# Optimization experiments

Measured on AMD Instinct MI355X. Metric: run time of the kernel, lower is better.

## Reference

```python
import jax, jax.numpy as jnp
from jax import lax

D_MODEL = 1024
BATCH = 8
SEQ = 2048
DEPTH = 2
DEC_BATCH = 128
DEC_SEQ = 8

N_HEADS_A = 8
HEAD_DK = 128
HEAD_DV = 128
D_QK = N_HEADS_A * HEAD_DK
D_VA = N_HEADS_A * HEAD_DV
D_CONV = 2 * D_QK + D_VA
CONV_W = 4
DELTA_CHUNK = 64
MLP_CHUNK = 128
N_GROUPS_B = 8
D_B = 1024
GROUP_DIM_B = D_B // N_GROUPS_B
D_FF = ((8 * D_MODEL // 3 + 255) // 256) * 256
SPLIT_POINTS = (D_CONV,
                D_CONV + D_VA,
                D_CONV + D_VA + N_HEADS_A,
                D_CONV + D_VA + 2 * N_HEADS_A,
                D_CONV + D_VA + 2 * N_HEADS_A + 2 * D_B)
D_IN = D_CONV + D_VA + 2 * N_HEADS_A + 2 * D_B + 2 * D_MODEL


def rms_norm(x, w, eps=1e-6):
    xf = x.astype(jnp.float32)
    y = xf * lax.rsqrt(jnp.mean(jnp.square(xf), axis=-1, keepdims=True) + eps)
    return (y * w.astype(jnp.float32)).astype(x.dtype)


def layer_norm(x, w, b, eps=1e-5):
    xf = x.astype(jnp.float32)
    xc = xf - jnp.mean(xf, axis=-1, keepdims=True)
    var = jnp.mean(jnp.square(xc), axis=-1, keepdims=True)
    return (xc * lax.rsqrt(var + eps) * w.astype(jnp.float32) + b.astype(jnp.float32)).astype(x.dtype)


def l2_normalize(x, eps=1e-6):
    xf = x.astype(jnp.float32)
    return xf * lax.rsqrt(jnp.sum(jnp.square(xf), axis=-1, keepdims=True) + eps)


def causal_short_conv(x, buf, w):
    t = x.shape[1]
    xp = jnp.concatenate([buf.astype(x.dtype), x], axis=1)
    y = sum(w[i] * xp[:, i:i + t] for i in range(CONV_W))
    return jax.nn.silu(y), xp[:, -(CONV_W - 1):]


def gated_delta_chunked(q, k, v, g, beta, s0):
    n, t, h, dk = q.shape
    dv = v.shape[-1]
    c = min(DELTA_CHUNK, t)
    pad = (-t) % c
    n_c = (t + pad) // c

    def prep(arr):
        arr = jnp.pad(arr, [(0, 0), (0, pad)] + [(0, 0)] * (arr.ndim - 2))
        arr = arr.reshape((n, n_c, c, h) + arr.shape[3:])
        return jnp.swapaxes(jnp.swapaxes(arr, 0, 1), 2, 3)

    q = prep(q * HEAD_DK ** -0.5)
    k = prep(k)
    v = prep(v)
    g = prep(g)
    beta = prep(beta)
    gc = jnp.cumsum(g, axis=-1)
    idx = jnp.arange(c)
    causal = idx[:, None] >= idx[None, :]
    strict = idx[:, None] > idx[None, :]
    decay = jnp.exp(jnp.where(causal, gc[..., :, None] - gc[..., None, :], -jnp.inf))
    k_beta = k * beta[..., None]
    a_mat = jnp.where(strict, jnp.einsum('mnhik,mnhjk->mnhij', k_beta, k) * decay, 0.0)
    rhs = jnp.concatenate([v * beta[..., None], k_beta * jnp.exp(gc)[..., None]], axis=-1)
    sol = lax.linalg.triangular_solve(a_mat + jnp.eye(c, dtype=jnp.float32), rhs,
                                      left_side=True, lower=True, unit_diagonal=True)
    u, w = sol[..., :dv], sol[..., dv:]
    qk = jnp.einsum('mnhik,mnhjk->mnhij', q, k) * decay

    def step(s, inp):
        q_c, k_c, u_c, w_c, g_c, qk_c = inp
        v_new = u_c - jnp.einsum('nhck,nhkv->nhcv', w_c, s)
        o_c = (jnp.einsum('nhck,nhkv->nhcv', q_c * jnp.exp(g_c)[..., None], s)
               + jnp.einsum('nhij,nhjv->nhiv', qk_c, v_new))
        g_last = g_c[..., -1:]
        s = (s * jnp.exp(g_last)[..., None]
             + jnp.einsum('nhck,nhcv->nhkv', k_c * jnp.exp(g_last - g_c)[..., None], v_new))
        return s, o_c

    s_final, o = lax.scan(step, s0, (q, k, u, w, gc, qk))
    o = jnp.swapaxes(jnp.swapaxes(o, 2, 3), 0, 1).reshape(n, n_c * c, h, dv)[:, :t]
    return o, s_final


def delta_branch(qkv, z, a, b, conv_buf, s0, conv_w, a_log, dt_bias, norm_w):
    n, t, _ = qkv.shape
    qkv_c, new_buf = causal_short_conv(qkv, conv_buf, conv_w)
    q, k, v = jnp.split(qkv_c, [D_QK, 2 * D_QK], axis=-1)
    q = l2_normalize(q.reshape(n, t, N_HEADS_A, HEAD_DK))
    k = l2_normalize(k.reshape(n, t, N_HEADS_A, HEAD_DK))
    v = v.reshape(n, t, N_HEADS_A, HEAD_DV).astype(jnp.float32)
    g = -jnp.exp(a_log.astype(jnp.float32)) * jax.nn.softplus(a.astype(jnp.float32) + dt_bias.astype(jnp.float32))
    beta = jax.nn.sigmoid(b.astype(jnp.float32))
    o, s_new = gated_delta_chunked(q, k, v, g, beta, s0.astype(jnp.float32))
    o = rms_norm(o, norm_w) * jax.nn.silu(z.reshape(n, t, N_HEADS_A, HEAD_DV).astype(jnp.float32))
    return o.reshape(n, t, D_VA).astype(qkv.dtype), new_buf, s_new.astype(s0.dtype)


def chunk_mlp_branch(uv, ln_w, ln_b, w_spatial, b_spatial):
    n, t, _ = uv.shape
    u, v = jnp.split(jax.nn.gelu(uv, approximate=False), 2, axis=-1)
    v = layer_norm(v, ln_w, ln_b)
    c = min(MLP_CHUNK, t)
    pad = (-t) % c
    n_c = (t + pad) // c
    vc = jnp.pad(v, [(0, 0), (0, pad), (0, 0)]).reshape(n, n_c, c, N_GROUPS_B, GROUP_DIM_B)
    idx = jnp.arange(c)
    ws = jnp.where(idx[:, None] >= idx[None, :], w_spatial[:, :c, :c], 0.0)
    mixed = (jnp.einsum('gij,nmjgd->nmigd', ws, vc)
             + jnp.swapaxes(b_spatial[:, :c], 0, 1)[:, :, None])
    mixed = mixed.reshape(n, n_c * c, D_B)[:, :t]
    last_start = ((t - 1) // MLP_CHUNK) * MLP_CHUNK
    return u * mixed, v[:, last_start:]


def trunk_layer(x, conv_buf, s0, norm_pre_mix, w_in, conv_w, a_log, dt_bias, delta_norm_w,
                sgu_ln_w, sgu_ln_b, w_spatial, b_spatial, w_proj_a, w_proj_b, w_out,
                norm_post_mix, norm_pre_ffn, w_ffn_in, w_ffn_out, norm_post_ffn):
    h = rms_norm(x, norm_pre_mix)
    proj = jnp.einsum('btd,de->bte', h, w_in)
    qkv, z, a, b, uv, gates = jnp.split(proj, SPLIT_POINTS, axis=-1)
    o_a, new_buf, s_new = delta_branch(qkv, z, a, b, conv_buf, s0, conv_w, a_log, dt_bias, delta_norm_w)
    o_b, v_rows = chunk_mlp_branch(uv, sgu_ln_w, sgu_ln_b, w_spatial, b_spatial)
    g_a, g_b = jnp.split(gates, 2, axis=-1)
    merged = (jax.nn.sigmoid(g_a) * jnp.einsum('bte,ed->btd', o_a, w_proj_a)
              + jax.nn.sigmoid(g_b) * jnp.einsum('bte,ed->btd', o_b, w_proj_b))
    x = x + rms_norm(jnp.einsum('btd,de->bte', merged, w_out), norm_post_mix)
    h = rms_norm(x, norm_pre_ffn)
    gate, up = jnp.split(jnp.einsum('btd,df->btf', h, w_ffn_in), 2, axis=-1)
    x = x + rms_norm(jnp.einsum('btf,fd->btd', jax.nn.silu(gate) * up, w_ffn_out), norm_post_ffn)
    return x, s_new, new_buf, v_rows


def setup_inputs(seed: int = 0) -> dict:
    key = jax.random.key(seed)
    ks = jax.random.split(key, 24)
    f32 = jnp.float32

    def nrm(k, shape, scale):
        return jax.random.normal(k, shape, f32) * scale

    def gain(k, shape):
        return 1.0 + 0.05 * jax.random.normal(k, shape, f32)

    dt = jax.random.uniform(ks[8], (DEPTH, N_HEADS_A), f32, 0.001, 0.1)
    return {
        "x_prompt": nrm(ks[0], (BATCH, SEQ, D_MODEL), 1.0),
        "x_sample": nrm(ks[1], (DEC_BATCH, DEC_SEQ, D_MODEL), 1.0),
        "state_delta": nrm(ks[2], (DEPTH, DEC_BATCH, N_HEADS_A, HEAD_DK, HEAD_DV), 0.1),
        "state_conv": nrm(ks[3], (DEPTH, DEC_BATCH, CONV_W - 1, D_CONV), 1.0),
        "norm_pre_mix": gain(ks[4], (DEPTH, D_MODEL)),
        "w_in": nrm(ks[5], (DEPTH, D_MODEL, D_IN), D_MODEL ** -0.5),
        "conv_w": nrm(ks[6], (DEPTH, CONV_W, D_CONV), CONV_W ** -0.5),
        "a_log": jnp.log(jax.random.uniform(ks[7], (DEPTH, N_HEADS_A), f32, 1.0, 16.0)),
        "dt_bias": jnp.log(jnp.expm1(dt)),
        "delta_norm_w": gain(ks[9], (DEPTH, HEAD_DV)),
        "sgu_ln_w": gain(ks[10], (DEPTH, D_B)),
        "sgu_ln_b": nrm(ks[11], (DEPTH, D_B), 0.02),
        "w_spatial": nrm(ks[12], (DEPTH, N_GROUPS_B, MLP_CHUNK, MLP_CHUNK), MLP_CHUNK ** -0.5),
        "b_spatial": 1.0 + 0.1 * jax.random.normal(ks[13], (DEPTH, N_GROUPS_B, MLP_CHUNK), f32),
        "w_proj_a": nrm(ks[14], (DEPTH, D_VA, D_MODEL), D_VA ** -0.5),
        "w_proj_b": nrm(ks[15], (DEPTH, D_B, D_MODEL), D_B ** -0.5),
        "w_out": nrm(ks[16], (DEPTH, D_MODEL, D_MODEL), D_MODEL ** -0.5),
        "norm_post_mix": gain(ks[17], (DEPTH, D_MODEL)),
        "norm_pre_ffn": gain(ks[18], (DEPTH, D_MODEL)),
        "w_ffn_in": nrm(ks[19], (DEPTH, D_MODEL, 2 * D_FF), D_MODEL ** -0.5),
        "w_ffn_out": nrm(ks[20], (DEPTH, D_FF, D_MODEL), D_FF ** -0.5),
        "norm_post_ffn": gain(ks[21], (DEPTH, D_MODEL)),
    }


def reference(x_prompt, x_sample, state_delta, state_conv, norm_pre_mix, w_in, conv_w, a_log,
              dt_bias, delta_norm_w, sgu_ln_w, sgu_ln_b, w_spatial, b_spatial, w_proj_a, w_proj_b,
              w_out, norm_post_mix, norm_pre_ffn, w_ffn_in, w_ffn_out, norm_post_ffn):
    y_p, y_s = x_prompt, x_sample
    conv0 = jnp.zeros((BATCH, CONV_W - 1, D_CONV), x_prompt.dtype)
    s_zero = jnp.zeros((BATCH, N_HEADS_A, HEAD_DK, HEAD_DV), state_delta.dtype)
    sd_p, sc_p, cv_p, sd_s, sc_s, cv_s = [], [], [], [], [], []
    for l in range(DEPTH):
        p = dict(norm_pre_mix=norm_pre_mix[l], w_in=w_in[l], conv_w=conv_w[l], a_log=a_log[l],
                 dt_bias=dt_bias[l], delta_norm_w=delta_norm_w[l], sgu_ln_w=sgu_ln_w[l],
                 sgu_ln_b=sgu_ln_b[l], w_spatial=w_spatial[l], b_spatial=b_spatial[l],
                 w_proj_a=w_proj_a[l], w_proj_b=w_proj_b[l], w_out=w_out[l],
                 norm_post_mix=norm_post_mix[l], norm_pre_ffn=norm_pre_ffn[l],
                 w_ffn_in=w_ffn_in[l], w_ffn_out=w_ffn_out[l], norm_post_ffn=norm_post_ffn[l])
        y_p, s_new, buf_new, v_rows = trunk_layer(y_p, conv0, s_zero, **p)
        sd_p.append(s_new)
        sc_p.append(buf_new)
        cv_p.append(v_rows)
        y_s, s_new, buf_new, v_rows = trunk_layer(y_s, state_conv[l], state_delta[l], **p)
        sd_s.append(s_new)
        sc_s.append(buf_new)
        cv_s.append(v_rows)
    return (y_p, y_s, jnp.stack(sd_p), jnp.stack(sc_p), jnp.stack(cv_p),
            jnp.stack(sd_s), jnp.stack(sc_s), jnp.stack(cv_s))
```

## Files before the change

### kernel.hip

```cpp
#include <hip/hip_runtime.h>
#include <hip/hip_cooperative_groups.h>
#include <cstdio>
#include <cstdint>
namespace cg = cooperative_groups;

#ifndef MK_ONE_LAUNCH
#define MK_ONE_LAUNCH 1
#endif

constexpr int NWAVES = 8;
constexpr int DM = 1024, NB = 8, SEQ = 2048, DEPTH = 2, NS = 128, TS_ = 8, NH = 8, HD = 128, DCONV = 3072, DB = 1024, DFF = 2816, DIN = 8208;
constexpr int TP = NB * SEQ, TSM = NS * TS_, TT = TP + TSM;
constexpr size_t O_YP = 0, O_YS = (size_t)TP * DM, O_SDP = O_YS + (size_t)TSM * DM, O_SCP = O_SDP + (size_t)DEPTH * NB * NH * HD * HD,
                 O_CVP = O_SCP + (size_t)DEPTH * NB * 3 * DCONV, O_SDS = O_CVP + (size_t)DEPTH * NB * 128 * DB, O_SCS = O_SDS + (size_t)DEPTH * NS * NH * HD * HD,
                 O_CVS = O_SCS + (size_t)DEPTH * NS * 3 * DCONV, O_END = O_CVS + (size_t)DEPTH * NS * TS_ * DB;
constexpr size_t MiB = 1u << 20;
constexpr int LD_OAB = 2112, LD_PAB = 2112;
constexpr size_t WS_CTL = 0, WS_AB = 1 * MiB, WS_RSTD = 3 * MiB, WS_EG = 3 * MiB + 512 * 1024, WS_W = 4 * MiB, W_LAYER = 41 * MiB;
constexpr size_t W_IN = 0, W_PAB = 17 * MiB, W_OUT = 21 * MiB + 256 * 1024, W_FIN = 23 * MiB + 512 * 1024, W_FOUT = 35 * MiB + 256 * 1024, W_SP = 40 * MiB + 768 * 1024;
constexpr size_t WS_A = 86 * MiB, WS_C = 188 * MiB, WS_D = 222 * MiB, WS_E = 290 * MiB, WS_REC = 358 * MiB, WS_QKVS = 502 * MiB, WS_END = 508 * MiB;
constexpr size_t WS_QKVRAW = WS_A, WS_ORAW = WS_A, WS_H = WS_A, WS_Z = WS_C, WS_MERGED = WS_C, WS_UV = WS_D, WS_Y = WS_D, WS_GT = WS_E,
                 WS_XB = WS_REC, WS_OAB = WS_A;
constexpr int REC_BYTES = 73728, R_WN = 0, R_QG = 16384, R_KGT = 32768, R_QK = 49152, R_U = 57344, REC_FRAG_BYTES = 57344;
constexpr int LDS_BYTES = 163840;
// ... 233 lines not shown
            if constexpr (SP2) {
            PG8_LDB(B0, 0, 0); PG8_LDB(B1, 0, 1); PG8_SCHED; PG8_LDA(At, 0, 0); PG8_STAGE(PG8_SA(1, 1), a1 + hstepA, voffA);
            PG8_WAIT_V(8); PG8_WAIT_L(0); PG8_BAR; if (cur.qm & 1) PG8_MMA(0, 0, At, B0); if (cur.qm & 2) PG8_MMA(0, 1, At, B1); PG8_BAR; PG8_SCHED;
            PG8_LDA(At, 0, 1); PG8_STAGE(PG8_SB(0, 0), b2, voffB); PG8_STAGE(PG8_SB(0, 1), b2 + hstepB, voffB); PG8_STAGE(PG8_SA(0, 0), a2, voffA);
            PG8_WAIT_V(8); PG8_WAIT_L(0); PG8_BAR; if (cur.qm & 4) PG8_MMA(1, 0, At, B0); if (cur.qm & 8) PG8_MMA(1, 1, At, B1); PG8_BAR; PG8_SCHED;
            PG8_LDB(B0, 1, 0); PG8_LDB(B1, 1, 1); PG8_SCHED; PG8_LDA(At, 1, 0); PG8_STAGE(PG8_SA(0, 1), a2 + hstepA, voffA);
            PG8_WAIT_V(8); PG8_WAIT_L(0); PG8_BAR; if (cur.qm & 1) PG8_MMA(0, 0, At, B0); if (cur.qm & 2) PG8_MMA(0, 1, At, B1); PG8_BAR; PG8_SCHED;
            PG8_LDA(At, 1, 1); PG8_STAGE(PG8_SB(1, 0), b3, voffB); PG8_STAGE(PG8_SB(1, 1), b3 + hstepB, voffB); PG8_STAGE(PG8_SA(1, 0), a3, voffA);
            PG8_WAIT_V(8); PG8_WAIT_L(0); PG8_BAR; if (cur.qm & 4) PG8_MMA(1, 0, At, B0); if (cur.qm & 8) PG8_MMA(1, 1, At, B1); PG8_BAR; PG8_SCHED;
            } else {
            PG8_LDB(B0, 0, 0); PG8_SCHED; PG8_LDA(At, 0, 0); PG8_STAGE(PG8_SA(1, 1), a1 + hstepA, voffA);
            PG8_WAIT_L(8); PG8_BAR; PG8_WAIT_L(0); PG8_MMA(0, 0, At, B0); PG8_BAR; PG8_SCHED;
            PG8_LDB(B1, 0, 1); PG8_STAGE(PG8_SB(0, 0), b2, voffB);
            PG8_BAR; PG8_WAIT_L(0); PG8_MMA(0, 1, At, B1); PG8_BAR;
            PG8_LDA(At, 0, 1); PG8_STAGE(PG8_SA(0, 0), a2, voffA);
            PG8_BAR; PG8_WAIT_L(0); PG8_MMA(1, 0, At, B0); PG8_BAR; PG8_SCHED;
            PG8_STAGE(PG8_SB(0, 1), b2 + hstepB, voffB);
            PG8_WAIT_V(6); PG8_BAR; PG8_MMA(1, 1, At, B1); PG8_BAR;
            PG8_LDB(B0, 1, 0); PG8_SCHED; PG8_LDA(At, 1, 0); PG8_STAGE(PG8_SA(0, 1), a2 + hstepA, voffA);
            PG8_WAIT_L(8); PG8_BAR; PG8_WAIT_L(0); PG8_MMA(0, 0, At, B0); PG8_BAR; PG8_SCHED;
            PG8_LDB(B1, 1, 1); PG8_STAGE(PG8_SB(1, 0), b3, voffB);
            PG8_BAR; PG8_WAIT_L(0); PG8_MMA(0, 1, At, B1); PG8_BAR;
            PG8_LDA(At, 1, 1); PG8_STAGE(PG8_SA(1, 0), a3, voffA);
            PG8_BAR; PG8_WAIT_L(0); PG8_MMA(1, 0, At, B0); PG8_BAR; PG8_SCHED;
            PG8_STAGE(PG8_SB(1, 1), b3 + hstepB, voffB);
            PG8_WAIT_V(6); PG8_BAR; PG8_MMA(1, 1, At, B1); PG8_BAR;
            }
        }
        if constexpr (ALIGN_EPI) { if (wr == 0) PG8_BAR; }
        if constexpr (!Epi::AFTER_DRAIN) { E(acc, cur, wr, wc, fr, fq); S.done(cur); }
        if (!has_next) break;
#pragma unroll
        for (int a = 0; a < 2; ++a)
#pragma unroll
            for (int b = 0; b < 2; ++b)
#pragma unroll
                for (int m = 0; m < 4; ++m)
#pragma unroll
                    for (int n = 0; n < 2; ++n) acc[a][b][m][n] = (f32x4){0.f, 0.f, 0.f, 0.f};
        cur = nxt; cA = nA; cB = nB; ++ui;
        if constexpr (ALIGN_EPI) { if (wr == 1) PG8_BAR; }
    }
    PG8_WAIT_V(0);
    if constexpr (!ALIGN_EPI) { if (wr == 0) PG8_BAR; }
    PG8_BAR;
#undef PG8_SA
#undef PG8_SB
#undef PG8_STAGE
#undef PG8_LDA
#undef PG8_LDB
#undef PG8_MMA
#undef PG8_WAIT_V
#undef PG8_WAIT_L
#undef PG8_BAR
#undef PG8_SCHED
}
}


#define LAS __attribute__((address_space(3)))
#define DI __device__ __forceinline__
typedef unsigned short bf16;
typedef unsigned v4u __attribute__((ext_vector_type(4)));
typedef unsigned v2u __attribute__((ext_vector_type(2)));
typedef float f32x4 __attribute__((ext_vector_type(4)));
#define LDS_WAIT() asm volatile("s_waitcnt lgkmcnt(0)" ::: "memory")

typedef __bf16 bfv2_ __attribute__((ext_vector_type(2)));
typedef float f32v2_ __attribute__((ext_vector_type(2)));
DI unsigned pk2(float lo, float hi) { return __builtin_bit_cast(unsigned, __builtin_convertvector((f32v2_){lo, hi}, bfv2_)); }
DI unsigned f2bf(float f) { unsigned u = __builtin_bit_cast(unsigned, f); return (u + 0x7fffu + ((u >> 16) & 1u)) >> 16; }
DI unsigned pk2s(float lo, float hi) { return f2bf(lo) | (f2bf(hi) << 16); }
DI float bflo(unsigned w) { return __uint_as_float(w << 16); }
DI float bfhi(unsigned w) { return __uint_as_float(w & 0xffff0000u); }
template <int K> DI float shx(float v) {
    if constexpr (K < 32) return __builtin_bit_cast(float, __builtin_amdgcn_ds_swizzle(__builtin_bit_cast(int, v), (K << 10) | 0x1f));
    else return __shfl_xor(v, 32);
}
DI float wave_sum(float v) {
    v += shx<1>(v); v += shx<2>(v); v += shx<4>(v); v += shx<8>(v); v += shx<16>(v); v += shx<32>(v);
    return v;
}
template <int N, int K> DI void wave_sum_step(float (&v)[N]) { float t[N];
#pragma unroll
    for (int i = 0; i < N; ++i) t[i] = shx<K>(v[i]);
#pragma unroll
    for (int i = 0; i < N; ++i) v[i] += t[i]; }
template <int N> DI void wave_sum_n(float (&v)[N]) {
    wave_sum_step<N, 1>(v); wave_sum_step<N, 2>(v); wave_sum_step<N, 4>(v); wave_sum_step<N, 8>(v); wave_sum_step<N, 16>(v); wave_sum_step<N, 32>(v);
}
DI float sigmoidf_(float x) { return __builtin_amdgcn_rcpf(1.0f + __expf(-x)); }
DI float siluf_(float x) { return x * __builtin_amdgcn_rcpf(1.0f + __expf(-x)); }
DI float rsq_(float x) { return __builtin_amdgcn_rsqf(x); }
DI float softplus_(float x) { const float y = __expf(x); return (y < 0.03f) ? y * (1.0f - y * (0.5f - y * (0.33333333f - 0.25f * y))) : __logf(1.0f + y); }

struct Args { const float* in[22]; float* out; unsigned char* ws; int ph_lo, ph_hi; };
struct KIn {
    DI const float* operator[](int k) const { auto kp = __builtin_amdgcn_kernarg_segment_ptr(); asm volatile("" : "+s"(kp));
        return ((const float* const __attribute__((address_space(4)))*)kp)[k]; }
};
struct Frame { LAS unsigned char* lds; int tid, lane, wave, G, bid; KIn in; float* out; unsigned char* ws; };

struct TrDesc { const float* W; const float* scale; bf16* WT; int ldsrc, k0, c0, ldk, n0, koff; };
DI void tr_load(const TrDesc& d, float (&wv_)[32], float (&sc_)[32], int lane) {
#pragma unroll
    for (int i = 0; i < 32; ++i) { const int kk = 2 * i + (lane >> 5); wv_[i] = d.W[(size_t)(d.k0 + kk) * d.ldsrc + d.c0 + (lane & 31)]; sc_[i] = d.scale ? d.scale[d.k0 + kk] : 1.0f; }
}
DI void tr_store(const TrDesc& d, const float (&wv_)[32], const float (&sc_)[32], LAS float* scr, int lane) {
#pragma unroll
    for (int i = 0; i < 32; ++i) { const int kk = 2 * i + (lane >> 5); scr[kk * 33 + (lane & 31)] = wv_[i] * sc_[i]; }
    LDS_WAIT(); asm volatile("" ::: "memory");
    const int c = lane & 7;
#pragma unroll
    for (int j = 0; j < 4; ++j) { const int n = (lane >> 3) + 8 * j; const LAS float* s = scr + (8 * c) * 33 + n;
        v4u o; o.x = pk2(s[0 * 33], s[1 * 33]); o.y = pk2(s[2 * 33], s[3 * 33]); o.z = pk2(s[4 * 33], s[5 * 33]); o.w = pk2(s[6 * 33], s[7 * 33]);
        *(v4u*)(d.WT + (size_t)(d.n0 + n) * d.ldk + d.koff + d.k0 + 8 * c) = o; }
    LDS_WAIT(); asm volatile("" ::: "memory");
}
constexpr int I_IN = 16 * 256, I_P = 16 * 32, I_FI = 16 * 176, I_FO = 44 * 32, I_L = I_IN + 3 * I_P + I_FI + I_FO, WT_CM = 3072;
DI TrDesc tr_decode(Frame& F, int it) {
    const int l = it / I_L; int r = it % I_L; unsigned char* wl = F.ws + WS_W + (size_t)l * W_LAYER; TrDesc d;
    if (r < I_IN) { const int kb = r / 256, nb = r % 256, n0 = 32 * nb, c0 = n0 + (n0 >= 4096 ? 16 : 0);
        d = TrDesc{F.in[5] + (size_t)l * DM * DIN, F.in[4] + l * DM, (bf16*)(wl + W_IN), DIN, 64 * kb, c0, DM, n0, 0}; return d; } r -= I_IN;
    if (r < I_P) { const int kb = r / 32, nb = r % 32; d = TrDesc{F.in[14] + (size_t)l * DM * DM, nullptr, (bf16*)(wl + W_PAB), DM, 64 * kb, 32 * nb, LD_PAB, 32 * nb, 0}; return d; } r -= I_P;
    if (r < I_P) { const int kb = r / 32, nb = r % 32; d = TrDesc{F.in[15] + (size_t)l * DM * DM, nullptr, (bf16*)(wl + W_PAB), DM, 64 * kb, 32 * nb, LD_PAB, 32 * nb, 1024}; return d; } r -= I_P;
    if (r < I_P) { const int kb = r / 32, nb = r % 32; d = TrDesc{F.in[16] + (size_t)l * DM * DM, nullptr, (bf16*)(wl + W_OUT), DM, 64 * kb, 32 * nb, DM, 32 * nb, 0}; return d; } r -= I_P;
    if (r < I_FI) { const int kb = r / 176, nb = r % 176, n0 = 32 * nb, p = n0 / 256, j = n0 % 256, c0 = (j < 128) ? 128 * p + j : DFF + 128 * p + (j - 128);
        d = TrDesc{F.in[19] + (size_t)l * DM * 2 * DFF, F.in[18] + l * DM, (bf16*)(wl + W_FIN), 2 * DFF, 64 * kb, c0, DM, n0, 0}; return d; } r -= I_FI;
    { const int kb = r / 32, nb = r % 32; d = TrDesc{F.in[20] + (size_t)l * DFF * DM, nullptr, (bf16*)(wl + W_FOUT), DM, 64 * kb, 32 * nb, DFF, 32 * nb, 0}; return d; }
}
DI void tr_range(Frame& F, int first, int last, int idx, int cnt) {
    LAS float* scr = (LAS float*)(F.lds + F.wave * 16384);
    const int it0 = first + idx;
    if (it0 < last) {
        float wa[32], sa[32], wb[32], sb[32];
        TrDesc d0 = tr_decode(F, it0); tr_load(d0, wa, sa, F.lane);
#pragma unroll 1
        for (int it = it0; it < last; it += cnt) {
            const bool hn = it + cnt < last;
            TrDesc d1 = d0; if (hn) { d1 = tr_decode(F, it + cnt); tr_load(d1, wb, sb, F.lane); }
            tr_store(d0, wa, sa, scr, F.lane);
            d0 = d1;
#pragma unroll
            for (int i = 0; i < 32; ++i) { wa[i] = wb[i]; sa[i] = sb[i]; }
        }
    }
}
DI void p0_weights(Frame& F) {
    tr_range(F, 0, I_L, F.bid * NWAVES + F.wave, F.G * NWAVES);
    for (int i = F.bid * 512 + F.tid; i < DEPTH * NH * 128 * 128; i += F.G * 512) { const int l = i >> 17, rem = i & 131071, ii = (rem >> 7) & 127, jj = rem & 127;
        ((bf16*)(F.ws + WS_W + (size_t)l * W_LAYER + W_SP))[rem] = (bf16)((jj <= ii) ? f2bf(F.in[12][i]) : 0u); }
}

DI void load_wab_lds(Frame& F, int lab) {
    __syncthreads();
    LAS float* wab = (LAS float*)F.lds;
    { const float* wp = F.in[5] + (size_t)lab * DM * DIN + 4096; const float* nw = F.in[4] + lab * DM; float a_[32], b_[32];
#pragma unroll
      for (int j = 0; j < 32; ++j) { const int i = F.tid + j * (NWAVES * 64), c = i & 15, k = i >> 4; a_[j] = wp[(size_t)k * DIN + c]; b_[j] = nw[k]; }
#pragma unroll
      for (int j = 0; j < 32; ++j) { const int i = F.tid + j * (NWAVES * 64), c = i & 15, k = i >> 4; wab[c * DM + k] = a_[j] * b_[j]; } }
    __syncthreads();
}
constexpr int RB = 4;
DI void rowprep(Frame& F, const f32x4 (&v)[RB][4], const int (&row)[RB], const bool (&ok)[RB], int lab) {
    float s[RB];
#pragma unroll
    for (int k = 0; k < RB; ++k) { s[k] = 0.f;
#pragma unroll
        for (int j = 0; j < 4; ++j) s[k] += (v[k][j].x * v[k][j].x + v[k][j].y * v[k][j].y) + (v[k][j].z * v[k][j].z + v[k][j].w * v[k][j].w); }
    wave_sum_n<RB>(s);
    float rstd[RB];
#pragma unroll
    for (int k = 0; k < RB; ++k) { rstd[k] = rsq_(s[k] * (1.0f / DM) + 1e-6f);
        if (ok[k]) {
            v2u* xb = (v2u*)((bf16*)(F.ws + WS_XB) + (size_t)row[k] * DM) + F.lane;
#pragma unroll
            for (int j = 0; j < 4; ++j) { const f32x4 t = v[k][j] * rstd[k]; v2u o; o.x = pk2(t.x, t.y); o.y = pk2(t.z, t.w); xb[64 * j] = o; } } }
    (void)lab;
}
DI void ab_pass(Frame& F, int lab) {
    const int gw = F.bid * NWAVES + F.wave, NGW = F.G * NWAVES, lane = F.lane;
    const LAS f32x4* wab = (const LAS f32x4*)F.lds;
    const bool b5 = lane & 32, b4 = lane & 16, b3 = lane & 8, b2 = lane & 4;
    const int cq = lane >> 2; const float dtb = F.in[8][lab * NH + (cq & 7)], alg = F.in[7][lab * NH + (cq & 7)];
    asm volatile("s_waitcnt vmcnt(0)" ::: "memory");
    const bf16* xbp = (const bf16*)(F.ws + WS_XB);
    v4u c0, c1, n0 = (v4u){0u, 0u, 0u, 0u}, n1 = n0;
    if (gw < TT) { const v4u* xp = (const v4u*)(xbp + (size_t)gw * DM) + lane * 2; n0 = xp[0]; n1 = xp[1]; }
#pragma unroll 1
    for (int row = gw; row < TT; row += NGW) {
        c0 = n0; c1 = n1;
        if (row + NGW < TT) { const v4u* xp = (const v4u*)(xbp + (size_t)(row + NGW) * DM) + lane * 2; n0 = xp[0]; n1 = xp[1]; }
        float x[16];
#pragma unroll
        for (int e = 0; e < 4; ++e) { x[2 * e] = bflo(c0[e]); x[2 * e + 1] = bfhi(c0[e]); x[8 + 2 * e] = bflo(c1[e]); x[8 + 2 * e + 1] = bfhi(c1[e]); }
        float p[16];
#pragma unroll
        for (int c = 0; c < 16; ++c) { p[c] = 0.f;
#pragma unroll
            for (int j = 0; j < 4; ++j) { const f32x4 w = wab[c * (DM / 4) + lane * 4 + j]; p[c] += (x[4 * j] * w.x + x[4 * j + 1] * w.y) + (x[4 * j + 2] * w.z + x[4 * j + 3] * w.w); }
            if ((c & 3) == 3) asm volatile("" ::: "memory"); }
        float q[8], r4[4], s2[2], t1;
#pragma unroll
        for (int i = 0; i < 8; ++i) { const float snd = b5 ? p[i] : p[8 + i], kp = b5 ? p[8 + i] : p[i]; q[i] = kp + shx<32>(snd); }
#pragma unroll
        for (int i = 0; i < 4; ++i) { const float snd = b4 ? q[i] : q[4 + i], kp = b4 ? q[4 + i] : q[i]; r4[i] = kp + shx<16>(snd); }
#pragma unroll
        for (int i = 0; i < 2; ++i) { const float snd = b3 ? r4[i] : r4[2 + i], kp = b3 ? r4[2 + i] : r4[i]; s2[i] = kp + shx<8>(snd); }
        { const float snd = b2 ? s2[0] : s2[1], kp = b2 ? s2[1] : s2[0]; t1 = kp + shx<4>(snd); }
        t1 += shx<2>(t1); t1 += shx<1>(t1);
        if ((lane & 3) == 0) { float rr_;
            if (cq < 8) { const float xx = t1 + dtb; const float sp = (xx > 20.f) ? xx : softplus_(xx); rr_ = -__expf(alg) * sp; } else rr_ = sigmoidf_(t1);
            ((float*)(F.ws + WS_AB))[(size_t)row * 16 + cq] = rr_; }
    }
}
DI void p0_rows(Frame& F) {
    load_wab_lds(F, 0);
    const int gw = F.bid * NWAVES + F.wave, NGW = F.G * NWAVES;
    for (int base = gw; base < TT; base += NGW * RB) {
        f32x4 v[RB][4]; int row[RB]; bool ok[RB];
#pragma unroll
        for (int k = 0; k < RB; ++k) { const int r = base + k * NGW; ok[k] = r < TT; row[k] = ok[k] ? r : base;
            const float* xr = (row[k] < TP) ? F.in[0] + (size_t)row[k] * DM : F.in[1] + (size_t)(row[k] - TP) * DM;
#pragma unroll
            for (int j = 0; j < 4; ++j) v[k][j] = ((const f32x4*)xr)[F.lane + 64 * j]; }
        rowprep(F, v, row, ok, 0);
    }
    ab_pass(F, 0);
}
DI void rows_residual(Frame& F, const bf16* Y, const float* w, bool x_from_in, bool fin, int lab) {
    if (!fin && lab >= 0) load_wab_lds(F, lab);
    const int gw = F.bid * NWAVES + F.wave, NGW = F.G * NWAVES;
    f32x4 ww[4];
#pragma unroll
    for (int j = 0; j < 4; ++j) ww[j] = ((const f32x4*)w)[F.lane + 64 * j];
    for (int base = gw; base < TT; base += NGW * RB) {
        f32x4 x[RB][4]; int row[RB]; bool ok[RB]; float s[RB];
        {
            f32x4 y[RB][4];
#pragma unroll
            for (int k = 0; k < RB; ++k) { const int r = base + k * NGW; ok[k] = r < TT; row[k] = ok[k] ? r : base;
                const float* xr = x_from_in ? ((row[k] < TP) ? F.in[0] + (size_t)row[k] * DM : F.in[1] + (size_t)(row[k] - TP) * DM) : F.out + (size_t)row[k] * DM;
                s[k] = 0.f;
#pragma unroll
                for (int j = 0; j < 4; ++j) { const v2u yw = ((const v2u*)(Y + (size_t)row[k] * DM))[F.lane + 64 * j]; y[k][j] = (f32x4){bflo(yw.x), bfhi(yw.x), bflo(yw.y), bfhi(yw.y)}; x[k][j] = ((const f32x4*)xr)[F.lane + 64 * j];
                    s[k] += (y[k][j].x * y[k][j].x + y[k][j].y * y[k][j].y) + (y[k][j].z * y[k][j].z + y[k][j].w * y[k][j].w); } }
            wave_sum_n<RB>(s);
#pragma unroll
            for (int k = 0; k < RB; ++k) { const float ry = rsq_(s[k] * (1.0f / DM) + 1e-6f);
#pragma unroll
                for (int j = 0; j < 4; ++j) { x[k][j] = x[k][j] + y[k][j] * ry * ww[j]; if (ok[k]) ((f32x4*)(F.out + (size_t)row[k] * DM))[F.lane + 64 * j] = x[k][j]; } }
        }
        if (!fin) rowprep(F, x, row, ok, lab);
    }
    if (!fin && lab >= 0) ab_pass(F, lab);
}

typedef short s16x4 __attribute__((ext_vector_type(4)));
typedef short bf16x8 __attribute__((ext_vector_type(8)));
typedef float f32x8 __attribute__((ext_vector_type(8)));
typedef float f32x16 __attribute__((ext_vector_type(16)));
typedef float f32x2_ __attribute__((ext_vector_type(2)));
typedef __bf16 bfv8 __attribute__((ext_vector_type(8)));
#define MFMA32(a, b, c) __builtin_amdgcn_mfma_f32_32x32x16_bf16((a), (b), (c), 0, 0, 0)
DI int crow(int reg, int h) { return (reg & 3) + 8 * (reg >> 2) + 4 * h; }
DI bf16x8 pack_lo(const f32x16& x) { const f32x8 v = __builtin_shufflevector(x, x, 0, 1, 2, 3, 4, 5, 6, 7); return __builtin_bit_cast(bf16x8, __builtin_convertvector(v, bfv8)); }
DI bf16x8 pack_hi(const f32x16& x) { const f32x8 v = __builtin_shufflevector(x, x, 8, 9, 10, 11, 12, 13, 14, 15); return __builtin_bit_cast(bf16x8, __builtin_convertvector(v, bfv8)); }
DI f32x16 zero16() { f32x16 z;
#pragma unroll
    for (int i = 0; i < 16; ++i) z[i] = 0.f; return z; }

DI void e1_conv_sample(Frame& F, int l) {
    const int gw = F.bid * NWAVES + F.wave, NGW = F.G * NWAVES, lane = F.lane;
    const bf16* raw = (const bf16*)(F.ws + WS_QKVRAW); bf16* qc = (bf16*)(F.ws + WS_QKVS);
    const float* cw = F.in[6] + (size_t)l * 4 * DCONV; const float* scin = F.in[3];
    for (int it = gw; it < TSM * 3; it += NGW) {
        const int srow = it / 3, part = it - 3 * srow, row = TP + srow, seq = srow / TS_, t = srow % TS_;
        const float* sc = scin + ((size_t)l * NS + seq) * 3 * DCONV;
        float* sco = F.out + O_SCS + ((size_t)l * NS + seq) * 3 * DCONV;
#pragma unroll 1
        for (int s0 = 0; s0 < 8; s0 += 4) {
            unsigned xw[4][4]; f32x2_ sv[4][4], wv[4][4];
#pragma unroll
            for (int i = 0; i < 4; ++i) { const int tt = t - 3 + i, si = (t + i) < 3 ? (t + i) : 2;
#pragma unroll
                for (int sg = 0; sg < 4; ++sg) { const int ch = part * 1024 + (s0 + sg) * 128 + 2 * lane;
                    xw[i][sg] = *(const unsigned*)(raw + (size_t)(tt >= 0 ? row - 3 + i : row) * DCONV + ch);
                    sv[i][sg] = *(const f32x2_*)(sc + (size_t)si * DCONV + ch); wv[i][sg] = *(const f32x2_*)(cw + i * DCONV + ch); } }
            float a0[4], a1[4], ss[4];
#pragma unroll
            for (int sg = 0; sg < 4; ++sg) { a0[sg] = 0.f; a1[sg] = 0.f;
#pragma unroll
                for (int i = 0; i < 4; ++i) { const int tt = t - 3 + i; const float x0 = tt >= 0 ? bflo(xw[i][sg]) : sv[i][sg].x, x1 = tt >= 0 ? bfhi(xw[i][sg]) : sv[i][sg].y; a0[sg] += wv[i][sg].x * x0; a1[sg] += wv[i][sg].y * x1; }
                if (t >= TS_ - 3) { const int ch = part * 1024 + (s0 + sg) * 128 + 2 * lane; *(f32x2_*)(sco + (size_t)(t - (TS_ - 3)) * DCONV + ch) = (f32x2_){bflo(xw[3][sg]), bfhi(xw[3][sg])}; }
                a0[sg] = siluf_(a0[sg]); a1[sg] = siluf_(a1[sg]); ss[sg] = a0[sg] * a0[sg] + a1[sg] * a1[sg]; }
            if (part < 2) wave_sum_n<4>(ss);
#pragma unroll
            for (int sg = 0; sg < 4; ++sg) { const float scl = (part < 2) ? rsq_(ss[sg] + 1e-6f) * (part == 0 ? 0.08838834764831845f : 1.0f) : 1.0f;
                *(unsigned*)(qc + (size_t)srow * DCONV + part * 1024 + (s0 + sg) * 128 + 2 * lane) = pk2(a0[sg] * scl, a1[sg] * scl); }
        }
    }
}

constexpr int PL_KN = 0, PL_QS = 17408, PL_RT = 34816, PL_AF = 71680, PL_AB = 89088, PL_T = 91648, PL_T0T = 100864, PL_G = 103424, PL_RT2 = 103936, PL_RTB = PL_RT2 - PL_RT;
constexpr int KN_LD = 136, RT_LD = 72, AF_LD = 68, AB_LD = 40, T_LD = 72, T0T_LD = 40;
DI bf16x8 lds_frag(const LAS unsigned char* p) { return *(const LAS bf16x8*)p; }
DI bf16x8 lds_frag_perm(const LAS unsigned char* p) {
    const s16x4 lo = *(const LAS s16x4*)p, hi = *(const LAS s16x4*)(p + 16); return __builtin_shufflevector(lo, hi, 0, 1, 2, 3, 4, 5, 6, 7); }
struct PrepIn { unsigned xr[3][11]; float gl, bl; };
DI void prep_load(Frame& F, int unit, PrepIn& pi) {
    const int c = unit & 31, h = (unit >> 5) & 7, b = unit >> 8, row0 = b * SEQ + 64 * c, i0 = 8 * F.wave, cp = F.lane;
    const bf16* raw = (const bf16*)(F.ws + WS_QKVRAW); const float* ab = (const float*)(F.ws + WS_AB);
    pi.gl = ab[(size_t)(row0 + F.lane) * 16 + h]; pi.bl = ab[(size_t)(row0 + F.lane) * 16 + 8 + h];
#pragma unroll
    for (int a = 0; a < 3; ++a) { const int col = a * 1024 + h * HD + 2 * cp;
#pragma unroll
        for (int ii = 0; ii < 11; ++ii) { const int tt = 64 * c + i0 - 3 + ii; pi.xr[a][ii] = *(const unsigned*)(raw + (size_t)(tt >= 0 ? row0 + i0 - 3 + ii : row0) * DCONV + col); } }
}
DI void prep_s1(Frame& F, int l, int unit, PrepIn& pi, int next_unit, int rtoff) {
    const int c = unit & 31, h = (unit >> 5) & 7, b = unit >> 8;
    const int row0 = b * SEQ + 64 * c, w = F.wave, lane = F.lane, r = lane & 31, hh = lane >> 5;
    LAS unsigned char* lds = F.lds;
    unsigned char* rec = F.ws + WS_REC + (size_t)unit * REC_BYTES;
    (void)c; (void)h; (void)b; (void)row0; (void)r; (void)hh; (void)rec; (void)w; (void)lds;
    const float* cw = F.in[6] + (size_t)l * 4 * DCONV;
    const float gl = pi.gl, bl = pi.bl;
    float gc = gl;
#pragma unroll
    for (int o = 1; o < 64; o <<= 1) { const float t = __shfl_up(gc, o); if (lane >= o) gc += t; }
    const float glast = __shfl(gc, 63);
    if (w == 0) { ((LAS float*)(lds + PL_G))[lane] = gc; ((LAS float*)(lds + PL_G))[64 + lane] = bl; if (lane == 0) ((float*)(F.ws + WS_EG))[unit] = __expf(glast); }
    {
        const int cp = lane, i0 = 8 * w;
#pragma unroll
        for (int a = 0; a < 3; ++a) {
            const int col = a * 1024 + h * HD + 2 * cp; float x[11][2];
#pragma unroll
            for (int ii = 0; ii < 11; ++ii) { const int tt = 64 * c + i0 - 3 + ii; x[ii][0] = tt >= 0 ? bflo(pi.xr[a][ii]) : 0.f; x[ii][1] = tt >= 0 ? bfhi(pi.xr[a][ii]) : 0.f; }
            float wv[4][2];
#pragma unroll
            for (int i = 0; i < 4; ++i) { const f32x2_ t2 = *(const f32x2_*)(cw + i * DCONV + col); wv[i][0] = t2.x; wv[i][1] = t2.y; }
            if (c == 31 && w == 7) {
                float* sco = F.out + O_SCP + ((size_t)l * NB + b) * 3 * DCONV + col;
#pragma unroll
                for (int j = 0; j < 3; ++j) { sco[(size_t)j * DCONV] = x[8 + j][0]; sco[(size_t)j * DCONV + 1] = x[8 + j][1]; }
            }
            float y[8][2];
#pragma unroll
            for (int rr = 0; rr < 8; ++rr)
#pragma unroll
                for (int e = 0; e < 2; ++e) { float acc = 0.f;
#pragma unroll
                    for (int i = 0; i < 4; ++i) acc += wv[i][e] * x[rr + i][e];
                    y[rr][e] = siluf_(acc); }
            if (a < 2) {
                float ssq[8];
#pragma unroll
                for (int rr = 0; rr < 8; ++rr) ssq[rr] = y[rr][0] * y[rr][0] + y[rr][1] * y[rr][1];
                wave_sum_n<8>(ssq);
#pragma unroll
                for (int rr = 0; rr < 8; ++rr) { const float sc = rsq_(ssq[rr] + 1e-6f) * (a == 0 ? 0.08838834764831845f : 1.0f); y[rr][0] *= sc; y[rr][1] *= sc; }
            }
            if (a == 0) {
#pragma unroll
                for (int rr = 0; rr < 8; ++rr) { const int i = i0 + rr; const float ei = __expf(__shfl(gc, i0 + rr));
                    *(LAS unsigned*)(lds + PL_QS + (i * KN_LD + 2 * cp) * 2) = pk2(y[rr][0], y[rr][1]);
                    const int dk = 2 * cp, fidx = (((i >> 5) * 4 + (dk >> 5)) * 2 + ((dk >> 4) & 1)), ln = (i & 31) + 32 * ((dk >> 2) & 1), el = ((dk >> 3) & 1) * 4 + (dk & 3);
                    *(unsigned*)(rec + R_QG + fidx * 1024 + ln * 16 + el * 2) = pk2(y[rr][0] * ei, y[rr][1] * ei); }
            } else {
                unsigned r0[4], r1[4];
#pragma unroll
                for (int rr = 0; rr < 8; ++rr) { const float bi_ = __shfl(bl, i0 + rr); const float f = (a == 1) ? bi_ * __expf(__shfl(gc, i0 + rr)) : bi_; const unsigned p0 = f2bf(y[rr][0] * f), p1 = f2bf(y[rr][1] * f);
                    if (rr & 1) { r0[rr >> 1] |= p0 << 16; r1[rr >> 1] |= p1 << 16; } else { r0[rr >> 1] = p0; r1[rr >> 1] = p1; } }
                const int n0 = (a == 1 ? 128 : 0) + 2 * cp;
                *(LAS v4u*)(lds + PL_RT + rtoff + (n0 * RT_LD + i0) * 2) = (v4u){r0[0], r0[1], r0[2], r0[3]};
                *(LAS v4u*)(lds + PL_RT + rtoff + ((n0 + 1) * RT_LD + i0) * 2) = (v4u){r1[0], r1[1], r1[2], r1[3]};
                if (a == 1) {
#pragma unroll
                    for (int rr = 0; rr < 8; ++rr) *(LAS unsigned*)(lds + PL_KN + ((i0 + rr) * KN_LD + 2 * cp) * 2) = pk2(y[rr][0], y[rr][1]);
                    float d[8];
#pragma unroll
                    for (int rr = 0; rr < 8; ++rr) d[rr] = __expf(glast - __shfl(gc, i0 + rr));
#pragma unroll
                    for (int e = 0; e < 2; ++e) { const int dk = 2 * cp + e; const int fidx = ((dk >> 5) * 2 + (i0 >> 5)) * 2 + ((i0 >> 4) & 1), el = ((i0 >> 3) & 1) * 4;
                        *(v2u*)(rec + R_KGT + fidx * 1024 + ((dk & 31)) * 16 + el * 2) = (v2u){pk2(y[0][e] * d[0], y[1][e] * d[1]), pk2(y[2][e] * d[2], y[3][e] * d[3])};
                        *(v2u*)(rec + R_KGT + fidx * 1024 + ((dk & 31) + 32) * 16 + el * 2) = (v2u){pk2(y[4][e] * d[4], y[5][e] * d[5]), pk2(y[6][e] * d[6], y[7][e] * d[7])}; }
                }
            }
        }
    }
    if (next_unit >= 0) prep_load(F, next_unit, pi);
}
DI void prep_s2(Frame& F, int unit) {
    const int c = unit & 31, h = (unit >> 5) & 7, b = unit >> 8;
    const int row0 = b * SEQ + 64 * c, w = F.wave, lane = F.lane, r = lane & 31, hh = lane >> 5;
    LAS unsigned char* lds = F.lds;
    unsigned char* rec = F.ws + WS_REC + (size_t)unit * REC_BYTES;
    (void)c; (void)h; (void)b; (void)row0; (void)r; (void)hh; (void)rec; (void)w; (void)lds;
    if (w < 6) {
        int ln_ = lane; asm volatile("" : "+v"(ln_)); const int r = ln_ & 31, hh = ln_ >> 5;
        const int ta = (w == 1 || w == 2 || w == 5) ? 1 : 0, tb = (w == 2 || w == 4 || w == 5) ? 1 : 0; const bool iskk = w < 3;
        f32x16 acc = zero16();
        const LAS unsigned char* ap = lds + PL_KN + ((32 * ta + r) * KN_LD + 8 * hh) * 2;
        const LAS unsigned char* bp = lds + (iskk ? PL_KN : PL_QS) + ((32 * tb + r) * KN_LD + 8 * hh) * 2;
#pragma unroll
        for (int ks = 0; ks < 8; ++ks) acc = MFMA32(lds_frag(ap + ks * 32), lds_frag(bp + ks * 32), acc);
        const LAS float* gcl = (const LAS float*)(lds + PL_G); const LAS float* bel = gcl + 64;
        const int cidx = 32 * tb + r; const float gcc = gcl[cidx];
// ... 609 lines not shown
```

Before: 2.341 ms.

## Compute gate projections with split-bf16 MFMA on per-wave 16-row tiles

```diff
diff --git a/kernel.hip b/kernel.hip
--- a/kernel.hip
+++ b/kernel.hip
@@ -409,15 +409,38 @@
         ((bf16*)(F.ws + WS_W + (size_t)l * W_LAYER + W_SP))[rem] = (bf16)((jj <= ii) ? f2bf(F.in[12][i]) : 0u); }
 }
 
+constexpr int WAB_LDB = 2064, WAB_LO = 16 * WAB_LDB;
 DI void load_wab_lds(Frame& F, int lab) {
     __syncthreads();
-    LAS float* wab = (LAS float*)F.lds;
     { const float* wp = F.in[5] + (size_t)lab * DM * DIN + 4096; const float* nw = F.in[4] + lab * DM; float a_[32], b_[32];
 #pragma unroll
       for (int j = 0; j < 32; ++j) { const int i = F.tid + j * (NWAVES * 64), c = i & 15, k = i >> 4; a_[j] = wp[(size_t)k * DIN + c]; b_[j] = nw[k]; }
 #pragma unroll
-      for (int j = 0; j < 32; ++j) { const int i = F.tid + j * (NWAVES * 64), c = i & 15, k = i >> 4; wab[c * DM + k] = a_[j] * b_[j]; } }
+      for (int j = 0; j < 32; ++j) { const int i = F.tid + j * (NWAVES * 64), c = i & 15, k = i >> 4; const float w = a_[j] * b_[j]; const unsigned hi = f2bf(w); const float lo = w - bflo(hi);
+          *(LAS unsigned short*)(F.lds + c * WAB_LDB + 2 * k) = (unsigned short)hi; *(LAS unsigned short*)(F.lds + WAB_LO + c * WAB_LDB + 2 * k) = (unsigned short)f2bf(lo); } }
     __syncthreads();
+}
+DI void ab_tile(Frame& F, int lab, int t) {
+    const int lane = F.lane, r = lane & 15, kg = lane >> 4;
+    asm volatile("s_waitcnt vmcnt(0)" ::: "memory");
+    const bf16* xp = (const bf16*)(F.ws + WS_XB) + (size_t)(16 * t + r) * DM + 8 * kg;
+    const LAS unsigned char* bp = F.lds + r * WAB_LDB + 16 * kg;
+    f32x4 acc = (f32x4){0.f, 0.f, 0.f, 0.f};
+#pragma unroll 1
+    for (int k0 = 0; k0 < 32; k0 += 8) {
+        v4u xa[8];
+#pragma unroll
+        for (int kk = 0; kk < 8; ++kk) xa[kk] = *(const v4u*)(xp + 32 * (k0 + kk));
+#pragma unroll
+        for (int kk = 0; kk < 8; ++kk) { const pg8::bf16x8 av = __builtin_bit_cast(pg8::bf16x8, xa[kk]);
+            const pg8::bf16x8 bh = *(const LAS pg8::bf16x8*)(bp + 64 * (k0 + kk)), bl = *(const LAS pg8::bf16x8*)(bp + WAB_LO + 64 * (k0 + kk));
+            acc = __builtin_amdgcn_mfma_f32_16x16x32_bf16(av, bh, acc, 0, 0, 0); acc = __builtin_amdgcn_mfma_f32_16x16x32_bf16(av, bl, acc, 0, 0, 0); }
+    }
+    const float dtb = F.in[8][lab * NH + (r & 7)], alg = F.in[7][lab * NH + (r & 7)];
+#pragma unroll
+    for (int reg = 0; reg < 4; ++reg) { const float a = acc[reg]; float rr_;
+        if (r < 8) { const float xx = a + dtb; const float sp = (xx > 20.f) ? xx : softplus_(xx); rr_ = -__expf(alg) * sp; } else rr_ = sigmoidf_(a);
+        ((float*)(F.ws + WS_AB))[(size_t)(16 * t + 4 * kg + reg) * 16 + r] = rr_; }
 }
 constexpr int RB = 4;
 DI void rowprep(Frame& F, const f32x4 (&v)[RB][4], const int (&row)[RB], const bool (&ok)[RB], int lab) {
@@ -436,82 +459,68 @@
             for (int j = 0; j < 4; ++j) { const f32x4 t = v[k][j] * rstd[k]; v2u o; o.x = pk2(t.x, t.y); o.y = pk2(t.z, t.w); xb[64 * j] = o; } } }
     (void)lab;
 }
-DI void ab_pass(Frame& F, int lab) {
-    const int gw = F.bid * NWAVES + F.wave, NGW = F.G * NWAVES, lane = F.lane;
-    const LAS f32x4* wab = (const LAS f32x4*)F.lds;
-    const bool b5 = lane & 32, b4 = lane & 16, b3 = lane & 8, b2 = lane & 4;
-    const int cq = lane >> 2; const float dtb = F.in[8][lab * NH + (cq & 7)], alg = F.in[7][lab * NH + (cq & 7)];
-    asm volatile("s_waitcnt vmcnt(0)" ::: "memory");
-    const bf16* xbp = (const bf16*)(F.ws + WS_XB);
-    v4u c0, c1, n0 = (v4u){0u, 0u, 0u, 0u}, n1 = n0;
-    if (gw < TT) { const v4u* xp = (const v4u*)(xbp + (size_t)gw * DM) + lane * 2; n0 = xp[0]; n1 = xp[1]; }
-#pragma unroll 1
-    for (int row = gw; row < TT; row += NGW) {
-        c0 = n0; c1 = n1;
-        if (row + NGW < TT) { const v4u* xp = (const v4u*)(xbp + (size_t)(row + NGW) * DM) + lane * 2; n0 = xp[0]; n1 = xp[1]; }
-        float x[16];
-#pragma unroll
-        for (int e = 0; e < 4; ++e) { x[2 * e] = bflo(c0[e]); x[2 * e + 1] = bfhi(c0[e]); x[8 + 2 * e] = bflo(c1[e]); x[8 + 2 * e + 1] = bfhi(c1[e]); }
-        float p[16];
-#pragma unroll
-        for (int c = 0; c < 16; ++c) { p[c] = 0.f;
-#pragma unroll
-            for (int j = 0; j < 4; ++j) { const f32x4 w = wab[c * (DM / 4) + lane * 4 + j]; p[c] += (x[4 * j] * w.x + x[4 * j + 1] * w.y) + (x[4 * j + 2] * w.z + x[4 * j + 3] * w.w); }
-            if ((c & 3) == 3) asm volatile("" ::: "memory"); }
-        float q[8], r4[4], s2[2], t1;
-#pragma unroll
-        for (int i = 0; i < 8; ++i) { const float snd = b5 ? p[i] : p[8 + i], kp = b5 ? p[8 + i] : p[i]; q[i] = kp + shx<32>(snd); }
-#pragma unroll
-        for (int i = 0; i < 4; ++i) { const float snd = b4 ? q[i] : q[4 + i], kp = b4 ? q[4 + i] : q[i]; r4[i] = kp + shx<16>(snd); }
-#pragma unroll
-        for (int i = 0; i < 2; ++i) { const float snd = b3 ? r4[i] : r4[2 + i], kp = b3 ? r4[2 + i] : r4[i]; s2[i] = kp + shx<8>(snd); }
-        { const float snd = b2 ? s2[0] : s2[1], kp = b2 ? s2[1] : s2[0]; t1 = kp + shx<4>(snd); }
-        t1 += shx<2>(t1); t1 += shx<1>(t1);
-        if ((lane & 3) == 0) { float rr_;
-            if (cq < 8) { const float xx = t1 + dtb; const float sp = (xx > 20.f) ? xx : softplus_(xx); rr_ = -__expf(alg) * sp; } else rr_ = sigmoidf_(t1);
-            ((float*)(F.ws + WS_AB))[(size_t)row * 16 + cq] = rr_; }
-    }
+DI void p0_batch(Frame& F, const int (&row)[RB], const bool (&ok)[RB]) {
+    f32x4 v[RB][4];
+#pragma unroll
+    for (int k = 0; k < RB; ++k) { const float* xr = (row[k] < TP) ? F.in[0] + (size_t)row[k] * DM : F.in[1] + (size_t)(row[k] - TP) * DM;
+#pragma unroll
+        for (int j = 0; j < 4; ++j) v[k][j] = ((const f32x4*)xr)[F.lane + 64 * j]; }
+    rowprep(F, v, row, ok, 0);
 }
 DI void p0_rows(Frame& F) {
     load_wab_lds(F, 0);
-    const int gw = F.bid * NWAVES + F.wave, NGW = F.G * NWAVES;
-    for (int base = gw; base < TT; base += NGW * RB) {
-        f32x4 v[RB][4]; int row[RB]; bool ok[RB];
-#pragma unroll
-        for (int k = 0; k < RB; ++k) { const int r = base + k * NGW; ok[k] = r < TT; row[k] = ok[k] ? r : base;
-            const float* xr = (row[k] < TP) ? F.in[0] + (size_t)row[k] * DM : F.in[1] + (size_t)(row[k] - TP) * DM;
-#pragma unroll
-            for (int j = 0; j < 4; ++j) v[k][j] = ((const f32x4*)xr)[F.lane + 64 * j]; }
-        rowprep(F, v, row, ok, 0);
-    }
-    ab_pass(F, 0);
+    const int slot = F.wave * F.G + F.bid, NGW = F.G * NWAVES;
+    for (int t = slot; t < TT / 16; t += NGW) {
+#pragma unroll 1
+        for (int it = 0; it < 4; ++it) { int row[RB]; bool ok[RB];
+#pragma unroll
+            for (int k = 0; k < RB; ++k) { row[k] = 16 * t + 4 * it + k; ok[k] = true; }
+            p0_batch(F, row, ok); }
+        ab_tile(F, 0, t);
+    }
+}
+DI void rows_batch(Frame& F, const bf16* Y, const f32x4 (&ww)[4], bool x_from_in, bool fin, int lab, const int (&row)[RB], const bool (&ok)[RB]) {
+    f32x4 x[RB][4]; float s[RB];
+    {
+        f32x4 y[RB][4];
+#pragma unroll
+        for (int k = 0; k < RB; ++k) {
+            const float* xr = x_from_in ? ((row[k] < TP) ? F.in[0] + (size_t)row[k] * DM : F.in[1] + (size_t)(row[k] - TP) * DM) : F.out + (size_t)row[k] * DM;
+            s[k] = 0.f;
+#pragma unroll
+            for (int j = 0; j < 4; ++j) { const v2u yw = ((const v2u*)(Y + (size_t)row[k] * DM))[F.lane + 64 * j]; y[k][j] = (f32x4){bflo(yw.x), bfhi(yw.x), bflo(yw.y), bfhi(yw.y)}; x[k][j] = ((const f32x4*)xr)[F.lane + 64 * j];
+                s[k] += (y[k][j].x * y[k][j].x + y[k][j].y * y[k][j].y) + (y[k][j].z * y[k][j].z + y[k][j].w * y[k][j].w); } }
+        wave_sum_n<RB>(s);
+#pragma unroll
+        for (int k = 0; k < RB; ++k) { const float ry = rsq_(s[k] * (1.0f / DM) + 1e-6f);
+#pragma unroll
+            for (int j = 0; j < 4; ++j) { x[k][j] = x[k][j] + y[k][j] * ry * ww[j]; if (ok[k]) ((f32x4*)(F.out + (size_t)row[k] * DM))[F.lane + 64 * j] = x[k][j]; } }
+    }
+    if (!fin) rowprep(F, x, row, ok, lab);
 }
 DI void rows_residual(Frame& F, const bf16* Y, const float* w, bool x_from_in, bool fin, int lab) {
-    if (!fin && lab >= 0) load_wab_lds(F, lab);
+    const bool tilemaj = !fin && lab >= 0;
+    if (tilemaj) load_wab_lds(F, lab);
     const int gw = F.bid * NWAVES + F.wave, NGW = F.G * NWAVES;
     f32x4 ww[4];
 #pragma unroll
     for (int j = 0; j < 4; ++j) ww[j] = ((const f32x4*)w)[F.lane + 64 * j];
-    for (int base = gw; base < TT; base += NGW * RB) {
-        f32x4 x[RB][4]; int row[RB]; bool ok[RB]; float s[RB];
-        {
-            f32x4 y[RB][4];
-#pragma unroll
-            for (int k = 0; k < RB; ++k) { const int r = base + k * NGW; ok[k] = r < TT; row[k] = ok[k] ? r : base;
-                const float* xr = x_from_in ? ((row[k] < TP) ? F.in[0] + (size_t)row[k] * DM : F.in[1] + (size_t)(row[k] - TP) * DM) : F.out + (size_t)row[k] * DM;
-                s[k] = 0.f;
-#pragma unroll
-                for (int j = 0; j < 4; ++j) { const v2u yw = ((const v2u*)(Y + (size_t)row[k] * DM))[F.lane + 64 * j]; y[k][j] = (f32x4){bflo(yw.x), bfhi(yw.x), bflo(yw.y), bfhi(yw.y)}; x[k][j] = ((const f32x4*)xr)[F.lane + 64 * j];
-                    s[k] += (y[k][j].x * y[k][j].x + y[k][j].y * y[k][j].y) + (y[k][j].z * y[k][j].z + y[k][j].w * y[k][j].w); } }
-            wave_sum_n<RB>(s);
-#pragma unroll
-            for (int k = 0; k < RB; ++k) { const float ry = rsq_(s[k] * (1.0f / DM) + 1e-6f);
-#pragma unroll
-                for (int j = 0; j < 4; ++j) { x[k][j] = x[k][j] + y[k][j] * ry * ww[j]; if (ok[k]) ((f32x4*)(F.out + (size_t)row[k] * DM))[F.lane + 64 * j] = x[k][j]; } }
-        }
-        if (!fin) rowprep(F, x, row, ok, lab);
-    }
-    if (!fin && lab >= 0) ab_pass(F, lab);
+    if (tilemaj) {
+        const int slot = F.wave * F.G + F.bid;
+        for (int t = slot; t < TT / 16; t += NGW) {
+#pragma unroll 1
+            for (int it = 0; it < 4; ++it) { int row[RB]; bool ok[RB];
+#pragma unroll
+                for (int k = 0; k < RB; ++k) { row[k] = 16 * t + 4 * it + k; ok[k] = true; }
+                rows_batch(F, Y, ww, x_from_in, fin, lab, row, ok); }
+            ab_tile(F, lab, t);
+        }
+    } else {
+        for (int base = gw; base < TT; base += NGW * RB) { int row[RB]; bool ok[RB];
+#pragma unroll
+            for (int k = 0; k < RB; ++k) { const int r = base + k * NGW; ok[k] = r < TT; row[k] = ok[k] ? r : base; }
+            rows_batch(F, Y, ww, x_from_in, fin, lab, row, ok); }
+    }
 }
 
 typedef short s16x4 __attribute__((ext_vector_type(4)));
```

Result: no change. 2.303 ms (-1.6%).
